# Kernel optimization log

Hardware: AMD Instinct MI355X
Metric: run time of the kernel (lower is better)

Reference implementation:

```python
import math
import jax
import jax.numpy as jnp
from jax import lax

D_MODEL = 2048
BATCH = 1
SEQ = 16384
DEPTH = 4

GRID_W = 64
CTX_LEN = 256
N_EVEN = (DEPTH + 1) // 2
N_ODD = DEPTH // 2

A_HEADS = 8
A_QK_DIM = 64
A_V_DIM = 2 * A_QK_DIM
A_QKV = A_HEADS * 2 * A_QK_DIM
B_HEADS = 8
B_HEAD_DIM = 128
B_QKV = B_HEADS * B_HEAD_DIM
WIN_R = 8
WIN_C = 16
S5_CH = 512
S5_GROUP = 16
S5_GROUPS = S5_CH // S5_GROUP
S5_STATE = 64
RET_HEADS = 12
RET_HEAD_DIM = 128
RET_WIDTH = RET_HEADS * RET_HEAD_DIM
RET_CHUNK = 128
EVEN_IN = 3 * A_QKV + 3 * B_QKV
EVEN_OUT = A_HEADS * A_V_DIM + B_QKV
ODD_IN = S5_CH + 4 * RET_WIDTH
ODD_OUT = S5_CH + RET_WIDTH
D_FF = -(-8 * D_MODEL // (3 * 256)) * 256

Q_BLOCK = 128
ROPE_BASE = 10000.0
EPS = 1e-6
NEG_INF = -1e30
F32 = jnp.float32


def rms_norm(x, w=None):
    xf = x.astype(F32)
    y = xf * lax.rsqrt(jnp.mean(xf * xf, axis=-1, keepdims=True) + EPS)
    if w is not None:
        y = y * w.astype(F32)
    return y.astype(x.dtype)


def modulate(h, shift, scale):
    return h * (1.0 + scale) + shift


def split_cols(t, sizes):
    outs, start = [], 0
    for s in sizes:
        outs.append(t[..., start:start + s])
        start += s
    return outs


def swiglu(h, w13, w2):
    a, b = jnp.split(h @ w13, 2, axis=-1)
    return (jax.nn.silu(a) * b) @ w2


def axial_rope_tables(n_tokens, dim):
    n_freq = dim // 4
    freq = ROPE_BASE ** (-jnp.arange(n_freq, dtype=F32) / n_freq)
    t = jnp.arange(n_tokens)
    row = (t // GRID_W).astype(F32)
    col = (t % GRID_W).astype(F32)
    ang = jnp.stack([row[:, None] * freq, col[:, None] * freq], axis=1)
    ang = jnp.broadcast_to(ang[:, :, None, :], (n_tokens, 2, 2, n_freq)).reshape(n_tokens, dim)
    return jnp.cos(ang), jnp.sin(ang)


def apply_axial_rope(x, cos, sin):
    shp = x.shape
    xr = x.reshape(shp[:-1] + (2, 2, shp[-1] // 4))
    rot = jnp.stack([-xr[..., 1, :], xr[..., 0, :]], axis=-2).reshape(shp)
    return (x * cos + rot * sin).astype(x.dtype)


def diff_attention(q1, q2, k1, k2, v, lam):
    b, h, nq, dqk = q1.shape
    nb = nq // Q_BLOCK
    scale = dqk ** -0.5

    def to_blocks(q):
        return jnp.moveaxis(q.reshape(b, h, nb, Q_BLOCK, dqk), 2, 0)

    def one_block(qs):
        qa, qb = qs
        s1 = jnp.einsum('bhqd,bhkd->bhqk', qa, k1).astype(F32) * scale
        s2 = jnp.einsum('bhqd,bhkd->bhqk', qb, k2).astype(F32) * scale
        p = jax.nn.softmax(s1, axis=-1) - lam * jax.nn.softmax(s2, axis=-1)
        return jnp.einsum('bhqk,bhkd->bhqd', p.astype(v.dtype), v)

    o = lax.map(one_block, (to_blocks(q1), to_blocks(q2)))
    return jnp.moveaxis(o, 0, 2).reshape(b, h, nq, v.shape[-1])


def softmax_attention(q, k, v):
    s = jnp.einsum('bhqd,bhkd->bhqk', q, k).astype(F32) * (q.shape[-1] ** -0.5)
    return jnp.einsum('bhqk,bhkd->bhqd', jax.nn.softmax(s, axis=-1).astype(v.dtype), v)


def neighborhood_attention(q, k, v, k_ctx, v_ctx, rpb):
    bsz, nh, n, dh = q.shape
    rows = n // GRID_W
    wr = min(WIN_R, rows)
    scale = dh ** -0.5
    qg = q.reshape(bsz, nh, rows, GRID_W, dh)
    kg = k.reshape(bsz, nh, rows, GRID_W, dh)
    vg = v.reshape(bsz, nh, rows, GRID_W, dh)
    r = jnp.arange(rows)
    r0 = jnp.clip(r - wr // 2, 0, rows - wr)
    ridx = r0[:, None] + jnp.arange(wr)[None, :]
    kw = kg[:, :, ridx].reshape(bsz, nh, rows, wr * GRID_W, dh)
    vw = vg[:, :, ridx].reshape(bsz, nh, rows, wr * GRID_W, dh)
    j = jnp.arange(GRID_W)
    c0 = jnp.clip(j - WIN_C // 2, 0, GRID_W - WIN_C)
    col_ok = (j[None, :] >= c0[:, None]) & (j[None, :] < c0[:, None] + WIN_C)
    col_ok = jnp.broadcast_to(col_ok[:, None, :], (GRID_W, wr, GRID_W)).reshape(GRID_W, wr * GRID_W)
    drow = ridx - r[:, None] + (WIN_R - 1)
    dcol = jnp.clip(j[None, :] - j[:, None] + (WIN_C - 1), 0, 2 * WIN_C - 2)
    bias = rpb.astype(F32)[:, drow][:, :, :, dcol]
    bias = bias.transpose(0, 1, 3, 2, 4).reshape(nh, rows, GRID_W, wr * GRID_W)
    s_loc = jnp.einsum('bhrqd,bhrkd->bhrqk', qg, kw).astype(F32) * scale + bias
    s_loc = jnp.where(col_ok, s_loc, NEG_INF)
    s_ctx = jnp.einsum('bhrqd,bhkd->bhrqk', qg, k_ctx).astype(F32) * scale
    p = jax.nn.softmax(jnp.concatenate([s_loc, s_ctx], axis=-1), axis=-1).astype(v.dtype)
    n_loc = wr * GRID_W
    o = (jnp.einsum('bhrqk,bhrkd->bhrqd', p[..., :n_loc], vw)
         + jnp.einsum('bhrqk,bhkd->bhrqd', p[..., n_loc:], v_ctx))
    return o.reshape(bsz, nh, n, dh)


def even_mixer(h, hc, w_in, w_out, lq1, lk1, lq2, lk2, subln_w, rpb, lambda_init,
               rope_cos, rope_sin, compute_ctx):
    sizes = [A_QKV] * 3 + [B_QKV] * 3
    qa, ka, va, qb, kb, vb = split_cols(h @ w_in, sizes)
    qac, kac, vac, qbc, kbc, vbc = split_cols(hc @ w_in, sizes)

    def a_qk(t):
        return t.reshape(t.shape[0], t.shape[1], A_HEADS, 2, A_QK_DIM).transpose(0, 2, 3, 1, 4)

    def heads(t, nh):
        return t.reshape(t.shape[0], t.shape[1], nh, -1).transpose(0, 2, 1, 3)

    def merge(o):
        return o.transpose(0, 2, 1, 3).reshape(o.shape[0], o.shape[2], -1)

    def a_out(o):
        return merge(rms_norm(o, subln_w) * (1.0 - lambda_init))

    lam = (jnp.exp(jnp.sum(lq1.astype(F32) * lk1.astype(F32)))
           - jnp.exp(jnp.sum(lq2.astype(F32) * lk2.astype(F32))) + lambda_init)
    q_a = apply_axial_rope(a_qk(qa), rope_cos, rope_sin)
    k_a = apply_axial_rope(a_qk(ka), rope_cos, rope_sin)
    q_ac, k_ac, v_ac = a_qk(qac), a_qk(kac), heads(vac, A_HEADS)
    k1 = jnp.concatenate([k_ac[:, :, 0], k_a[:, :, 0]], axis=2)
    k2 = jnp.concatenate([k_ac[:, :, 1], k_a[:, :, 1]], axis=2)
    v_all = jnp.concatenate([v_ac, heads(va, A_HEADS)], axis=2)
    o_a = a_out(diff_attention(q_a[:, :, 0], q_a[:, :, 1], k1, k2, v_all, lam))
    k_bc, v_bc = heads(kbc, B_HEADS), heads(vbc, B_HEADS)
    o_b = merge(neighborhood_attention(heads(qb, B_HEADS), heads(kb, B_HEADS), heads(vb, B_HEADS),
                                       k_bc, v_bc, rpb))
    y = jnp.concatenate([o_a, o_b], axis=-1).astype(h.dtype) @ w_out
    if not compute_ctx:
        return y, None
    o_ac = a_out(diff_attention(q_ac[:, :, 0], q_ac[:, :, 1], k_ac[:, :, 0], k_ac[:, :, 1], v_ac, lam))
    o_bc = merge(softmax_attention(heads(qbc, B_HEADS), k_bc, v_bc))
    yc = jnp.concatenate([o_ac, o_bc], axis=-1).astype(hc.dtype) @ w_out
    return y, yc


def s5_discretize(lam_re, lam_im, b_re, b_im, log_step):
    lr, li = lam_re.astype(F32), lam_im.astype(F32)
    dt = jnp.exp(log_step.astype(F32))[:, None]
    mag = jnp.exp(lr * dt)
    ar, ai = mag * jnp.cos(li * dt), mag * jnp.sin(li * dt)
    den = lr * lr + li * li
    nr, ni = ar - 1.0, ai
    fr = (nr * lr + ni * li) / den
    fi = (ni * lr - nr * li) / den
    br_, bi_ = b_re.astype(F32), b_im.astype(F32)
    bbr = fr[..., None] * br_ - fi[..., None] * bi_
    bbi = fr[..., None] * bi_ + fi[..., None] * br_
    return ar, ai, bbr, bbi


def _linear_recurrence_op(e1, e2):
    a1r, a1i, b1r, b1i = e1
    a2r, a2i, b2r, b2i = e2
    return (a1r * a2r - a1i * a2i, a1r * a2i + a1i * a2r,
            a2r * b1r - a2i * b1i + b2r, a2r * b1i + a2i * b1r + b2i)


def s5_scan(u, ar, ai, bbr, bbi, h0, reverse):
    xr = jnp.einsum('bngc,gpc->bngp', u, bbr)
    xi = jnp.einsum('bngc,gpc->bngp', u, bbi)
    if h0 is not None:
        h0r, h0i = h0
        pos = -1 if reverse else 0
        xr = xr.at[:, pos].add(ar * h0r - ai * h0i)
        xi = xi.at[:, pos].add(ar * h0i + ai * h0r)
    a_r = jnp.broadcast_to(ar, xr.shape)
    a_i = jnp.broadcast_to(ai, xr.shape)
    _, _, hr, hi = lax.associative_scan(_linear_recurrence_op, (a_r, a_i, xr, xi), axis=1, reverse=reverse)
    return hr, hi


def s5_readout(hr, hi, c_re, c_im):
    return jnp.einsum('bngp,gcp->bngc', hr, c_re) - jnp.einsum('bngp,gcp->bngc', hi, c_im)


def s5_glu(y, w_glu):
    y = jax.nn.gelu(y.reshape(y.shape[0], y.shape[1], S5_CH))
    return y * jax.nn.sigmoid(y @ w_glu.astype(F32))


def s5_mixer(u, uc, lam_re, lam_im, b_re, b_im, c_re, c_im, log_step, d_skip, w_glu, compute_ctx):
    def groups(t):
        return t.astype(F32).reshape(t.shape[0], t.shape[1], S5_GROUPS, S5_GROUP)

    ug, ucg = groups(u), groups(uc)
    d = d_skip.astype(F32).reshape(S5_GROUPS, S5_GROUP)
    y = ug * d
    yc = ucg * d if compute_ctx else None
    for direction, reverse in ((0, False), (1, True)):
        ar, ai, bbr, bbi = s5_discretize(lam_re[direction], lam_im[direction], b_re[direction],
                                         b_im[direction], log_step[direction])
        cr, ci = c_re[direction].astype(F32), c_im[direction].astype(F32)
        hcr, hci = s5_scan(ucg, ar, ai, bbr, bbi, None, reverse)
        end = 0 if reverse else -1
        hr, hi = s5_scan(ug, ar, ai, bbr, bbi, (hcr[:, end], hci[:, end]), reverse)
        y = y + s5_readout(hr, hi, cr, ci)
        if compute_ctx:
            yc = yc + s5_readout(hcr, hci, cr, ci)
    out = s5_glu(y, w_glu).astype(u.dtype)
    if not compute_ctx:
        return out, None
    return out, s5_glu(yc, w_glu).astype(uc.dtype)


def retention_chunkwise(q, k, v, log_g, s0):
    b, h, n, d = q.shape
    nc = n // RET_CHUNK
    idx = jnp.arange(RET_CHUNK, dtype=F32)
    diff = idx[:, None] - idx[None, :]
    intra = jnp.where(diff >= 0, jnp.exp(log_g[:, None, None] * jnp.maximum(diff, 0.0)), 0.0)
    q_dec = jnp.exp(log_g[:, None] * (idx + 1.0))[:, :, None]
    k_dec = jnp.exp(log_g[:, None] * (RET_CHUNK - 1.0 - idx))[:, :, None]
    c_dec = jnp.exp(log_g * RET_CHUNK)[:, None, None]

    def chunks(t):
        return jnp.moveaxis(t.reshape(b, h, nc, RET_CHUNK, t.shape[-1]), 2, 0)
# ... rest of the reference not shown
```

## Files before the change

### kernel.hip

```cpp
#include <hip/hip_runtime.h>
#include <cstdio>
#include <cstdint>

#define LAS __attribute__((address_space(3)))
#define GAS __attribute__((address_space(1)))
typedef unsigned short bf16_t;
typedef short bf16x8 __attribute__((ext_vector_type(8)));
typedef short s16x4 __attribute__((ext_vector_type(4)));
typedef float f32x2 __attribute__((ext_vector_type(2)));
typedef float f32x4 __attribute__((ext_vector_type(4)));
typedef float f32x16 __attribute__((ext_vector_type(16)));
typedef unsigned u32x2 __attribute__((ext_vector_type(2)));
typedef unsigned u32x4 __attribute__((ext_vector_type(4)));

typedef _Float16 h16;
typedef _Float16 h16x8 __attribute__((ext_vector_type(8)));
typedef _Float16 h16x4 __attribute__((ext_vector_type(4)));
typedef float f32x8 __attribute__((ext_vector_type(8)));
__device__ __forceinline__ void ld8h(const h16* p, f32x4& a, f32x4& b) { const h16x8 h = *(const h16x8*)p; const f32x8 f = __builtin_convertvector(h, f32x8); a = (f32x4){f[0], f[1], f[2], f[3]}; b = (f32x4){f[4], f[5], f[6], f[7]}; }
__device__ __forceinline__ void st8h(h16* p, const f32x4 a, const f32x4 b) { const f32x8 f = {a.x, a.y, a.z, a.w, b.x, b.y, b.z, b.w}; *(h16x8*)p = __builtin_convertvector(f, h16x8); }
constexpr int DM = 2048, SEQ = 16384, NCTX = 256, NT = SEQ + NCTX;
constexpr int DFF = 5632, LDP = 6144;
constexpr int NIN_E = 6144, NIN_O = 6656;
constexpr float LOG2E = 1.4426950408889634f;
constexpr float EPS = 1e-6f;

constexpr size_t MiB = 1u << 20;
constexpr size_t WS_CTL = 0, CTL_ZERO_BYTES = 1 * MiB;
constexpr size_t WS_MOD = 1 * MiB;
constexpr size_t WS_ROPE = WS_MOD + 512 * 1024;
constexpr size_t WS_LAM = WS_ROPE + 64 * 1024;
constexpr size_t WS_WIN = 2 * MiB;
constexpr size_t WS_WOUT = WS_WIN + 4 * 26 * MiB;
constexpr size_t WS_W13 = WS_WOUT + 4 * 8 * MiB;
constexpr size_t WS_W2 = WS_W13 + 4 * 44 * MiB;
constexpr size_t WS_XW = WS_W2 + 4 * 22 * MiB;
constexpr size_t WS_H = WS_XW + 130 * MiB;
constexpr size_t WS_PROJ = WS_H + 65 * MiB;
constexpr size_t WS_MIX = WS_PROJ + 195 * MiB;
constexpr size_t WS_U = WS_MIX + 65 * MiB;
constexpr size_t WS_Y2 = WS_U + 33 * MiB;
constexpr size_t WS_OR = WS_Y2 + 65 * MiB;
constexpr size_t WS_O1 = WS_OR + 195 * MiB;
constexpr size_t WS_UC = WS_O1 + 65 * MiB;
constexpr size_t WS_A2 = WS_UC + 20 * MiB;
constexpr size_t WS_E = WS_A2 + 40 * MiB;
constexpr size_t WS_YG = WS_E + 40 * MiB;
constexpr size_t WS_W1T = WS_YG + 17 * MiB;
constexpr size_t WS_W2T = WS_W1T + 8 * MiB;
constexpr size_t WS_WGT = WS_W2T + 16 * MiB;
constexpr size_t WS_END = WS_WGT + 1 * MiB;
static_assert((size_t)NT * DM * 4 <= 130 * MiB && (size_t)NT * LDP * 2 <= 195 * MiB && (size_t)NT * 1536 * 4 * 2 <= 195 * MiB, "ws map");

constexpr int CW_BAR = 4096, BAR_STRIDE = 4096, CW_KM = 131072;

constexpr int RING_BYTES = 131072;
constexpr int LDSCTL_OFF = RING_BYTES, MISC_OFF = LDSCTL_OFF + 320;
constexpr int LDS_BYTES = 147456;

__device__ __forceinline__ float bf2f(unsigned short b) { return __uint_as_float((unsigned)b << 16); }
__device__ __forceinline__ unsigned cvt_pk_bf16(float lo, float hi) { unsigned r; asm volatile("v_cvt_pk_bf16_f32 %0, %1, %2" : "=v"(r) : "v"(lo), "v"(hi)); return r; }
template <int M> __device__ __forceinline__ float swz_xor(float v) { return __int_as_float(__builtin_amdgcn_ds_swizzle(__float_as_int(v), (M << 10) | 0x1f)); }
__device__ __forceinline__ float half_sum32(float v) { v += swz_xor<1>(v); v += swz_xor<2>(v); v += swz_xor<4>(v); v += swz_xor<8>(v); v += swz_xor<16>(v); return v; }
__device__ __forceinline__ float wave_sum(float v) {
    v = half_sum32(v);
    auto rr = __builtin_amdgcn_permlane32_swap(__float_as_uint(v), __float_as_uint(v), false, false);
    return __uint_as_float(rr[0]) + __uint_as_float(rr[1]);
}
__device__ __forceinline__ float wave_max(float v) {
    v = fmaxf(v, swz_xor<1>(v)); v = fmaxf(v, swz_xor<2>(v)); v = fmaxf(v, swz_xor<4>(v)); v = fmaxf(v, swz_xor<8>(v)); v = fmaxf(v, swz_xor<16>(v));
    auto rr = __builtin_amdgcn_permlane32_swap(__float_as_uint(v), __float_as_uint(v), false, false);
    return fmaxf(__uint_as_float(rr[0]), __uint_as_float(rr[1]));
}
__device__ __forceinline__ float xor32(float v, int hi) { auto rr = __builtin_amdgcn_permlane32_swap(__float_as_uint(v), __float_as_uint(v), false, false); return __uint_as_float(hi ? rr[0] : rr[1]); }
__device__ __forceinline__ float silu_f(float x) { return x / (1.f + __expf(-x)); }
__device__ __forceinline__ int lane_now() { int l; asm volatile("v_mbcnt_lo_u32_b32 %0, -1, 0\n\tv_mbcnt_hi_u32_b32 %0, -1, %0" : "=v"(l)); return l; }
#define LDS_WAIT() asm volatile("s_waitcnt lgkmcnt(0)" ::: "memory")
#define VM_WAIT() asm volatile("s_waitcnt vmcnt(0)" ::: "memory")

namespace pg8 {
constexpr int BM = 256, BK = 64, HALF = 128, HTB = HALF * BK * 2, STAGE_BYTES = 8 * HTB, NXCD = 8, WGM = 8;
__host__ __device__ __forceinline__ int lds_byte(int r, int c) { const int st = (r >> 4) * 2 + (c >> 5), rr = r & 15, cc = c & 31, ob = rr * 64 + cc * 2; return st * 1024 + (ob ^ (((ob >> 9) & 1) << 5)); }
__host__ __device__ __forceinline__ void stage_rc(int b, int& R, int& C) { const int st = b / 1024, sb = b % 1024, swz = sb ^ (((sb >> 9) & 1) << 5); R = (st >> 1) * 16 + swz / 64; C = (st & 1) * 32 + (swz % 64) / 2; }
__host__ __device__ __forceinline__ int perm32(int rho) { const int n = rho >> 4, i = rho & 15; return 8 * (i >> 2) + 4 * n + (i & 3); }

struct Unit { int pm, pn, kt0, ntu; };
struct Gemm { const bf16_t* A; const bf16_t* Bt; int M, N, K, lda, ldb; };
// ... 853 lines not shown
struct Frame {
    LAS unsigned char* lds; char* ldsg;
    int wave, vcu, G, gw, NGW;
};

template <int MODE>
__device__ __forceinline__ void transpose_item(const float* __restrict__ W, int K, int N, bf16_t* __restrict__ WT, LAS float* scr, int item, int lane) {
    const int nblk = N / 32, kb = item / nblk, nb = item % nblk, k0 = 64 * kb, n0 = 32 * nb;
#pragma unroll 8
    for (int i = 0; i < 32; ++i) { const int kk = 2 * i + (lane >> 5); scr[kk * 33 + (lane & 31)] = W[(size_t)(k0 + kk) * N + n0 + (lane & 31)]; }
    LDS_WAIT(); asm volatile("" ::: "memory");
    int d0;
    if (MODE == 1) { const int half = n0 >= DFF ? 1 : 0, j0 = n0 - half * DFF; d0 = (j0 >> 7) * 256 + half * 128 + (j0 & 127); } else d0 = n0;
    const int c = lane & 7;
#pragma unroll
    for (int j = 0; j < 4; ++j) { const int n = (lane >> 3) + 8 * j; const LAS float* s = scr + (8 * c) * 33 + n;
        u32x4 o; o.x = cvt_pk_bf16(s[0 * 33], s[1 * 33]); o.y = cvt_pk_bf16(s[2 * 33], s[3 * 33]); o.z = cvt_pk_bf16(s[4 * 33], s[5 * 33]); o.w = cvt_pk_bf16(s[6 * 33], s[7 * 33]);
        *(u32x4*)(WT + (size_t)(d0 + n) * K + k0 + 8 * c) = o; }
    LDS_WAIT(); asm volatile("" ::: "memory");
}

struct Args { const float* in[31]; float* out; unsigned char* ws; int ph_lo, ph_hi, li, pad; };
enum { I_X = 0, I_C, I_CTX, I_CCTX, I_ADAW, I_ADAB, I_N1W, I_N2W, I_W13, I_W2, I_EWIN, I_EWOUT, I_LQ1, I_LK1, I_LQ2, I_LK2, I_SUBLN, I_RPB,
       I_OWIN, I_OWOUT, I_LAMRE, I_LAMIM, I_BRE, I_BIM, I_CRE, I_CIM, I_LOGSTEP, I_S5D, I_WGLU, I_DECAY, I_FNW };
constexpr int PH_PER_LAYER = 10, P_FINAL = 1 + 4 * PH_PER_LAYER, NPHASE = P_FINAL + 1;

typedef __attribute__((address_space(4))) const unsigned char* kaptr_t;
__device__ __forceinline__ const float* ldin(int i) {
    kaptr_t ka = (kaptr_t)__builtin_amdgcn_kernarg_segment_ptr();
    unsigned off = (unsigned)i * 8u; asm volatile("" : "+s"(off));
    const unsigned long long pv = *(const unsigned long long __attribute__((address_space(4)))*)(ka + off);
    return (const float*)(const GAS float*)pv;
}

constexpr int IT_IN_E = 32 * (NIN_E / 32), IT_IN_O = 32 * (NIN_O / 32), IT_OUT = 32 * 64, IT_13 = 32 * (2 * DFF / 32), IT_2 = (DFF / 64) * 64;
constexpr int IT_LAYER_E = IT_IN_E + IT_OUT + IT_13 + IT_2, IT_LAYER_O = IT_IN_O + IT_OUT + IT_13 + IT_2;
constexpr int IT_TR = 2 * IT_LAYER_E + 2 * IT_LAYER_O;
#ifndef CV_P0
#define CV_P0 61900
#endif
#ifndef CV_P1
#define CV_P1 68900
#endif
#ifndef CV_P2
#define CV_P2 75400
#endif
#ifndef CV_P3
#define CV_P3 78400
#endif
#ifndef CV_P4
#define CV_P4 84900
#endif
#ifndef CV_P5
#define CV_P5 91900
#endif
#ifndef CV_P6
#define CV_P6 98400
#endif
__device__ __forceinline__ int cv_bound(int t) { return t <= 0 ? CV_P0 : t == 1 ? CV_P1 : t == 2 ? CV_P2 : t == 3 ? CV_P3 : t == 4 ? CV_P4 : t == 5 ? CV_P5 : t == 6 ? CV_P6 : IT_TR; }
static_assert(CV_P0 >= IT_IN_E + IT_OUT, "layer 0 in/out weights are needed right after the prologue");
static_assert(CV_P1 >= IT_LAYER_E && CV_P2 >= IT_LAYER_E + IT_IN_O + IT_OUT && CV_P3 >= IT_LAYER_E + IT_LAYER_O, "conversion deadline (layers 0/1)");
static_assert(CV_P4 >= IT_LAYER_E + IT_LAYER_O + IT_IN_E + IT_OUT && CV_P5 >= 2 * IT_LAYER_E + IT_LAYER_O && CV_P6 >= 2 * IT_LAYER_E + IT_LAYER_O + IT_IN_O + IT_OUT, "conversion deadline (layers 2/3)");
static_assert(CV_P0 <= CV_P1 && CV_P1 <= CV_P2 && CV_P2 <= CV_P3 && CV_P3 <= CV_P4 && CV_P4 <= CV_P5 && CV_P5 <= CV_P6 && CV_P6 <= IT_TR, "monotone");
__device__ __forceinline__ void conv_item(int r, unsigned char* ws, LAS float* scr, int plane) {
    const int pair = r / (IT_LAYER_E + IT_LAYER_O); r -= pair * (IT_LAYER_E + IT_LAYER_O);
    int L, odd; if (r < IT_LAYER_E) { L = 2 * pair; odd = 0; } else { L = 2 * pair + 1; odd = 1; r -= IT_LAYER_E; }
    const int itin = odd ? IT_IN_O : IT_IN_E, nin = odd ? NIN_O : NIN_E;
    if (r < itin) { const float* W = odd ? ldin(I_OWIN) + (size_t)pair * DM * NIN_O : ldin(I_EWIN) + (size_t)pair * DM * NIN_E;
        transpose_item<0>(W, DM, nin, (bf16_t*)(ws + WS_WIN + (size_t)L * 26 * MiB), scr, r, plane); return; } r -= itin;
    if (r < IT_OUT) { const float* W = (odd ? ldin(I_OWOUT) : ldin(I_EWOUT)) + (size_t)pair * DM * DM;
        transpose_item<0>(W, DM, DM, (bf16_t*)(ws + WS_WOUT + (size_t)L * 8 * MiB), scr, r, plane); return; } r -= IT_OUT;
    if (r < IT_13) { transpose_item<1>(ldin(I_W13) + (size_t)L * DM * 2 * DFF, DM, 2 * DFF, (bf16_t*)(ws + WS_W13 + (size_t)L * 44 * MiB), scr, r, plane); return; } r -= IT_13;
    transpose_item<0>(ldin(I_W2) + (size_t)L * DFF * DM, DFF, DM, (bf16_t*)(ws + WS_W2 + (size_t)L * 22 * MiB), scr, r, plane);
}
__global__ void __launch_bounds__(512, 2) fwd(Args args) {
    extern __shared__ __attribute__((aligned(16))) unsigned char lds_raw[];
    Frame F;
    F.lds = (LAS unsigned char*)lds_raw; F.ldsg = (char*)lds_raw;
    F.wave = __builtin_amdgcn_readfirstlane((int)threadIdx.x >> 6);
    F.G = gridDim.x; { const int bx = blockIdx.x; F.vcu = (F.G % 8 == 0) ? (bx % 8) * (F.G / 8) + bx / 8 : bx; }
    F.gw = F.vcu * 8 + F.wave; F.NGW = F.G * 8;
    unsigned char* ws = (unsigned char*)ldin(32);
    unsigned* ctl = (unsigned*)(ws + WS_CTL);
    for (int u = threadIdx.x; u < (LDS_BYTES - LDSCTL_OFF) / 4; u += 512) ((LAS unsigned*)(F.lds + LDSCTL_OFF))[u] = 0u;
    __syncthreads();
    const int lo = args.ph_lo, hi = args.ph_hi;
    volatile LAS unsigned* MISC = (volatile LAS unsigned*)(F.lds + MISC_OFF);
    XcdBarrier bar; bar.bar = ctl + CW_BAR + args.li * BAR_STRIDE; bar.x = 0; bar.st = nullptr;
    if (hi - lo > 1) bar = xcd_barrier_post(ctl + CW_BAR + args.li * BAR_STRIDE, MISC + 8);
#define IN(k) (lo <= (k) && (k) < hi)
#define SEAM(k) do { if (IN(k) && IN((k) + 1)) xcd_barrier(bar); } while (0)

#define TAIL_CONV(nwg_, t_) do { const int nbusy_ = (nwg_) % pG; const int lo_ = cv_bound(t_), hi_ = cv_bound((t_) + 1); \
        if ((int)blockIdx.x >= nbusy_ && lo_ < hi_) { asm volatile("s_waitcnt vmcnt(0) lgkmcnt(0)" ::: "memory"); __syncthreads(); LAS float* scr_ = (LAS float*)(F.lds + pwave * 16384); const int nidle_ = pG - nbusy_; \
            for (int it = lo_ + ((int)blockIdx.x - nbusy_) * 8 + pwave; it < hi_; it += nidle_ * 8) conv_item(it, wsp, scr_, plane); } } while (0)
#define MOD ((float*)(wsp + WS_MOD))
#define ROPE ((float*)(wsp + WS_ROPE))
#define LAMV ((float*)(wsp + WS_LAM))
#define XW ((h16*)(wsp + WS_XW))
#define Hb ((bf16_t*)(wsp + WS_H))
#define PROJ ((bf16_t*)(wsp + WS_PROJ))
#define ACT ((bf16_t*)(wsp + WS_PROJ))
#define MIX ((bf16_t*)(wsp + WS_MIX))
#define Ub ((float*)(wsp + WS_U))
#define Y2 ((float*)(wsp + WS_Y2))
#define ORb ((float*)(wsp + WS_OR))
#define O1 ((float*)(wsp + WS_O1))
#define KVb ((h16*)(wsp + WS_OR))
#define SINb ((bf16_t*)(wsp + WS_OR + 100 * MiB))
#define UCb ((bf16_t*)(wsp + WS_UC))
#define A2b ((bf16_t*)(wsp + WS_A2))
#define Eb ((float*)(wsp + WS_E))
#define YGb ((bf16_t*)(wsp + WS_YG))
#define W1Tb ((bf16_t*)(wsp + WS_W1T))
#define W2Tb ((bf16_t*)(wsp + WS_W2T))
#define WGTb ((bf16_t*)(wsp + WS_WGT))
#define SLAB ((float*)(wsp + WS_O1))
#define modL (MOD + (size_t)(L * 2) * 12288)
#define PH_BEGIN unsigned long long wsi_ = (unsigned long long)ws; asm volatile("" : "+s"(wsi_)); unsigned char* wsp = (unsigned char*)(GAS unsigned char*)wsi_; \
    int pG = F.G, pvcu = F.vcu, pwave = F.wave; asm volatile("" : "+s"(pG), "+s"(pvcu), "+s"(pwave)); const int pgw = pvcu * 8 + pwave, pNGW = pG * 8; (void)pgw; (void)pNGW; \
    const int plane = lane_now(); const int ptid = pwave * 64 + plane; (void)ptid;

    if (IN(0)) { PH_BEGIN
        {
            const float* cv = ldin(I_C); const float* ccv = ldin(I_CCTX);
            LAS f32x4* red = (LAS f32x4*)F.lds;
            const int jc = ptid & 31, kq = ptid >> 5;
            for (int it = blockIdx.x; it < 4 * 96; it += pG) {
// ... 57 lines not shown
                    }
                }
                if (ptid < 128) {
                    const int dir = ptid >> 6, p = ptid & 63;
                    const int pg = (jl2 * 2 + dir) * 32 + g;
                    const float dt = expf(ldin(I_LOGSTEP)[pg]);
                    const float lr = ldin(I_LAMRE)[pg * 64 + p], li = ldin(I_LAMIM)[pg * 64 + p];
                    const float mag = expf(lr * dt); float sn, cs; sincosf(li * dt, &sn, &cs);
                    const float ar = mag * cs, ai = mag * sn, den = lr * lr + li * li, nr = ar - 1.f, ni = ai;
                    const float fr = (nr * lr + ni * li) / den, fi = (ni * lr - nr * li) / den;
                    float pr[17], pi[17]; pr[0] = 1.f; pi[0] = 0.f;
#pragma unroll
                    for (int q = 1; q < 17; ++q) { pr[q] = pr[q - 1] * ar - pi[q - 1] * ai; pi[q] = pr[q - 1] * ai + pi[q - 1] * ar; }
                    bf16_t* W1r = W1Tb + (size_t)((jl2 * 32 + g) * 256 + dir * 128 + 2 * p) * 256;
                    const float* bre = ldin(I_BRE) + (size_t)(pg * 64 + p) * 16; const float* bim = ldin(I_BIM) + (size_t)(pg * 64 + p) * 16;
#pragma unroll
                    for (int c = 0; c < 16; ++c) { const float br = bre[c], bi = bim[c]; const float bbr = fr * br - fi * bi, bbi = fr * bi + fi * br;
#pragma unroll
                        for (int t = 0; t < 16; ++t) { const float per = dir ? pr[t] : pr[15 - t], pei = dir ? pi[t] : pi[15 - t]; const float vr = per * bbr - pei * bbi, vi = per * bbi + pei * bbr;
                            W1r[t * 16 + c] = (bf16_t)(cvt_pk_bf16(vr, 0.f) & 0xffffu); W1r[256 + t * 16 + c] = (bf16_t)(cvt_pk_bf16(vi, 0.f) & 0xffffu); } }
                    bf16_t* W2 = W2Tb + (size_t)((jl2 * 32 + g) * 256) * 512 + 256 + dir * 128 + 2 * p;
                    const float* cre = ldin(I_CRE) + (size_t)(pg * 16) * 64 + p; const float* cim = ldin(I_CIM) + (size_t)(pg * 16) * 64 + p;
#pragma unroll
                    for (int cp = 0; cp < 16; ++cp) { const float cr = cre[cp * 64], ci = cim[cp * 64];
#pragma unroll
                        for (int t = 0; t < 16; ++t) { const float per = dir ? pr[16 - t] : pr[t + 1], pei = dir ? pi[16 - t] : pi[t + 1]; const float zr = cr * per - ci * pei, zi = cr * pei + ci * per;
                            *(unsigned*)(W2 + (size_t)(t * 16 + cp) * 512) = cvt_pk_bf16(zr, -zi); } }
                }
                __syncthreads();
            }
        }
        {
            LAS float* scr = (LAS float*)(F.lds + pwave * 16384);
            constexpr int IT_ROPE = 64, IT_XW = NCTX, IT_LAM = 1, IT_WG = 2 * 128;
            constexpr int IT_ALL = CV_P0 + IT_ROPE + IT_XW + IT_LAM + IT_WG;
            for (int it = pgw; it < IT_ALL; it += pNGW) {
                int r = it;
                if (r < CV_P0) { conv_item(r, ws, scr, plane); continue; }
                r += IT_TR - CV_P0;
                r -= IT_TR;
                if (r < IT_ROPE) { const int idx = r * 64 + plane, pos = idx >> 4, f = idx & 15;
                    const float freq = powf(10000.f, -(float)f / 16.f); const float ang = (float)pos * freq; float sn, cs; sincosf(ang, &sn, &cs);
                    ROPE[idx * 2] = cs; ROPE[idx * 2 + 1] = sn; continue; }
                r -= IT_ROPE;
                if (r < IT_XW) { const float* src = ldin(I_CTX) + (size_t)r * DM;
#pragma unroll
                    for (int j = 0; j < 4; ++j) { const int c = 8 * (plane + 64 * j); st8h(XW + (size_t)r * DM + c, *(const f32x4*)(src + c), *(const f32x4*)(src + c + 4)); }
                    continue; }
                r -= IT_XW;
                if (r >= IT_LAM) { r -= IT_LAM; const int j2 = r >> 7; transpose_item<0>(ldin(I_WGLU) + (size_t)j2 * 512 * 512, 512, 512, WGTb + (size_t)j2 * 512 * 512, scr, r & 127, plane); continue; }
                {
                    for (int je = 0; je < 2; ++je) {
                        const float a = wave_sum(ldin(I_LQ1)[je * 64 + plane] * ldin(I_LK1)[je * 64 + plane]);
                        const float b = wave_sum(ldin(I_LQ2)[je * 64 + plane] * ldin(I_LK2)[je * 64 + plane]);
                        const float li = 0.8f - 0.6f * expf(-0.3f * (float)(2 * je));
                        if (plane == 0) { LAMV[je * 2] = expf(a) - expf(b) + li; LAMV[je * 2 + 1] = 1.f - li; }
                    }
                }
            }
        }
    }
    SEAM(0);

    for (int L = 0; L < 4; ++L) {
        const int pb = 1 + L * PH_PER_LAYER;
        const bool odd = (L & 1) != 0; const int jl = L >> 1;
#define NORM_LOAD(F32_, n_, r_) do { const int nl_ = min((n_), NT - 1); \
            if (F32_) { const float* p_ = xin + (size_t)(nl_ - NCTX) * DM + 8 * plane; _Pragma("unroll") for (int j = 0; j < 4; ++j) { r_[2 * j] = *(const u32x4*)(p_ + 512 * j); r_[2 * j + 1] = *(const u32x4*)(p_ + 512 * j + 4); } } \
            else { const h16* p_ = XW + (size_t)nl_ * DM + 8 * plane; _Pragma("unroll") for (int j = 0; j < 4; ++j) r_[j] = *(const u32x4*)(p_ + 512 * j); } } while (0)
#define NORM_CVT(F32_, r_, v_) do { if (F32_) { _Pragma("unroll") for (int j = 0; j < 8; ++j) v_[j] = __builtin_bit_cast(f32x4, r_[(F32_) ? j : 0]); } \
            else { _Pragma("unroll") for (int j = 0; j < 4; ++j) { const f32x8 f_ = __builtin_convertvector(__builtin_bit_cast(h16x8, r_[j]), f32x8); v_[2 * j] = (f32x4){f_[0], f_[1], f_[2], f_[3]}; v_[2 * j + 1] = (f32x4){f_[4], f_[5], f_[6], f_[7]}; } } } while (0)
#define NORM_LATENT(which, F32_) do { int n = NCTX + pgw; \
// ... 24 lines not shown
                    const int col = 4 * ptid; \
                    const h16x4 hx = *(const h16x4*)(XW + (size_t)r * DM + col); \
                    f32x4 a = __builtin_convertvector(hx, f32x4); \
                    if (nparts > 0) { f32x4 s[11]; const float* sp = SLAB + (size_t)r * DM + col; \
                        _Pragma("unroll") for (int pp = 0; pp < 8; ++pp) s[pp] = *(const f32x4*)(sp + (size_t)pp * NCTX * DM); \
                        _Pragma("unroll") for (int pp = 8; pp < 11; ++pp) s[pp] = *(const f32x4*)(sp + (size_t)(nparts > 8 ? pp : 0) * NCTX * DM); \
                        _Pragma("unroll") for (int pp = 0; pp < 8; ++pp) a = a + s[pp]; \
                        if (nparts > 8) a = a + ((s[8] + s[9]) + s[10]); \
                        *(h16x4*)(XW + (size_t)r * DM + col) = __builtin_convertvector(a, h16x4); } \
                    const float ps = wave_sum((a.x * a.x + a.y * a.y) + (a.z * a.z + a.w * a.w)); \
                    if (plane == 0) red[pwave] = ps; \
                    const float* mv = modL + 12288; const float* shp = mv + ((which) ? 3 : 0) * DM; const float* scp = mv + ((which) ? 4 : 1) * DM; \
                    const f32x4 w4 = *(const f32x4*)(nw + col), s4 = *(const f32x4*)(scp + col), h4 = *(const f32x4*)(shp + col); \
                    __syncthreads(); \
                    const float tot = ((red[0] + red[1]) + (red[2] + red[3])) + ((red[4] + red[5]) + (red[6] + red[7])); \
                    const float rstd = rsqrtf(tot * (1.f / DM) + EPS); \
                    const f32x4 y = a * rstd * w4 * (s4 + 1.f) + h4; \
                    u32x2 pk; pk.x = cvt_pk_bf16(y.x, y.y); pk.y = cvt_pk_bf16(y.z, y.w); \
                    *(u32x2*)(Hb + (size_t)r * DM + col) = pk; \
                    __syncthreads(); \
                } } \
              \
            if (xin != nullptr) NORM_LATENT(which, 1); else NORM_LATENT(which, 0); } while (0)

        if (IN(pb + 0)) { NORM_PHASE(0); }
        SEAM(pb + 0);

        if (IN(pb + 1)) { PH_BEGIN
            if (!odd) {
                pg8::Gemm g{Hb, (const bf16_t*)(ws + WS_WIN + (size_t)L * 26 * MiB), NT, NIN_E, DM, DM, DM};
                pg8::StaticOrder S; S.init(NT / 256, NIN_E / 256, pG, (int)blockIdx.x, 0);
                pg8::EpiEvenIn E{PROJ, ROPE, ctl + CW_KM + jl * 32};
                pg8::gemm_phase<pg8::EpiEvenIn, pg8::StaticOrder, true, true>(F.lds, g, S, E, pwave);
                TAIL_CONV(S.nwg, 2 * L);

            } else {
                pg8::Gemm g{Hb, (const bf16_t*)(ws + WS_WIN + (size_t)L * 26 * MiB), NT, NIN_O, DM, DM, DM};
                pg8::StaticOrder S; S.init(NT / 256, NIN_O / 256, pG, (int)blockIdx.x, 0);
                pg8::EpiOddIn2 E{PROJ, UCb, A2b};
                pg8::gemm_phase<pg8::EpiOddIn2, pg8::StaticOrder, true, true>(F.lds, g, S, E, pwave);
                TAIL_CONV(S.nwg, 2 * L);

            }
        }
        SEAM(pb + 1);

        {
        if (IN(pb + 2)) { PH_BEGIN
            if (!odd) {
                const float lam = LAMV[jl * 2], omli = LAMV[jl * 2 + 1];
                const float* subln = ldin(I_SUBLN) + jl * 128;
                for (int ui = pvcu; ui < 520; ui += pG) {
                    int h, row0, seq;
                    if (ui < 512) { h = ui >> 6; row0 = NCTX + (ui & 63) * 256; seq = NT; } else { h = ui - 512; row0 = 0; seq = NCTX; }
                    const float* kmp = (const float*)(ctl + CW_KM) + (jl * 8 + h) * 4;
                    da::diff_unit(PROJ, h, row0, seq, kmp[0] + kmp[1], kmp[2] + kmp[3], lam, omli, subln, O1, MIX, F.ldsg, pwave);
                }
                __syncthreads();
                for (int ui = pvcu; ui < 520; ui += pG) {
                    int h, qb; if (ui < 512) { h = ui >> 6; qb = ui & 63; } else { h = ui - 512; qb = -1; }
                    rt::na_unit(PROJ, h, qb, ldin(I_RPB) + (size_t)(jl * 8 + h) * 15 * 31, MIX, F.ldsg, pwave);
                }
            } else {
                {
                    pg8::Gemm g{UCb, W1Tb + (size_t)jl * 32 * 256 * 256, 32 * 1280, 256, 256, 256, 256};
                    pg8::BatchOrder S{160, pG, (int)blockIdx.x};
                    pg8::EpiS5E E{Eb};
                    pg8::gemm_phase<pg8::EpiS5E, pg8::BatchOrder, true, true>(F.lds, g, S, E, pwave);
                }
                for (int ui = (pvcu + pG - (20 % pG)) % pG; ui < 12 * rt::NCH; ui += pG) {
                    const int h = ui / rt::NCH, k = ui % rt::NCH;
                    const float lgf = -log1pf(expf(-ldin(I_DECAY)[(jl * 2 + 0) * 12 + h])) * LOG2E, lgr = -log1pf(expf(-ldin(I_DECAY)[(jl * 2 + 1) * 12 + h])) * LOG2E;
                    rt::kv_unit(PROJ, h, k, lgf, lgr, KVb, F.ldsg, pwave);
                }
            }
        }
        SEAM(pb + 2);

        if (odd && IN(pb + 3)) { PH_BEGIN
            for (int it = pvcu; it < 64; it += pG) {
                const int dir = it >> 5, g = it & 31, p = plane;
                const int pg = (jl * 2 + dir) * 32 + g;
                const float lr = ldin(I_LAMRE)[pg * 64 + p], li = ldin(I_LAMIM)[pg * 64 + p];
                const float dt = expf(ldin(I_LOGSTEP)[pg]);
                const float mag = expf(16.f * lr * dt); float sn, cs; sincosf(16.f * li * dt, &sn, &cs);
                const float ar = mag * cs, ai = mag * sn;
                const float* Eg = Eb + (size_t)(g * 1280) * 256 + dir * 128 + 2 * p; bf16_t* Hg = A2b + (size_t)(g * 1280) * 512 + 256 + dir * 128 + 2 * p;
                LAS f32x2* segT = (LAS f32x2*)F.lds;
                float hr = 0.f, hi2 = 0.f, pwr = 1.f, pwi = 0.f;
                const int s0 = 130 * pwave;
#define S5ROW(s_) (dir == 0 ? ((s_) < 16 ? (s_) : 240 + (s_)) : ((s_) < 16 ? 15 - (s_) : 1295 - (s_)))
                for (int b = 0; b < 5; ++b) {
// ... 62 lines not shown
                const int h = ui / rt::NCH, k = ui % rt::NCH;
                const float lgf = -log1pf(expf(-ldin(I_DECAY)[(jl * 2 + 0) * 12 + h])) * LOG2E, lgr = -log1pf(expf(-ldin(I_DECAY)[(jl * 2 + 1) * 12 + h])) * LOG2E;
                rt::out_unit(PROJ, h, k, lgf, lgr, SINb, MIX, F.ldsg, pwave);
            }
            __syncthreads();
        }
        if (odd) SEAM(pb + 4);
        if (odd && IN(pb + 5)) { PH_BEGIN
            pg8::Gemm g{YGb, WGTb + (size_t)jl * 512 * 512, NT, 512, 512, 512, 512};
            pg8::StaticOrder S; S.init(NT / 256, 2, pG, (int)blockIdx.x, 0);
            pg8::EpiGlu E{YGb, MIX};
            pg8::gemm_phase<pg8::EpiGlu, pg8::StaticOrder, true, true>(F.lds, g, S, E, pwave);
        }
        if (odd) SEAM(pb + 5);
        }

        if (IN(pb + 6)) { PH_BEGIN
            pg8::Gemm g{MIX, (const bf16_t*)(ws + WS_WOUT + (size_t)L * 8 * MiB), NT, DM, DM, DM, DM};
            pg8::SplitOrder S; S.so.init(64, DM / 256, pG, (int)blockIdx.x, 1); S.nmini = L == 3 ? 0 : 64; S.ntp = 4;
            pg8::EpiResid E{XW, L == 0 ? ldin(I_X) : nullptr, modL + 2 * DM, modL + 12288 + 2 * DM, SLAB};
            pg8::gemm_phase<pg8::EpiResid, pg8::SplitOrder, true, true>(F.lds, g, S, E, pwave);

        }
        SEAM(pb + 6);

        if (IN(pb + 7)) { NORM_PHASE(1); }
        SEAM(pb + 7);

        if (IN(pb + 8)) { PH_BEGIN
            pg8::Gemm g{Hb, (const bf16_t*)(ws + WS_W13 + (size_t)L * 44 * MiB), NT, 2 * DFF, DM, DM, DM};
            pg8::StaticOrder S; S.init(L == 3 ? 64 : 65, 2 * DFF / 256, pG, (int)blockIdx.x, L == 3 ? 1 : 0);
            pg8::EpiSwiglu E{ACT};
            pg8::gemm_phase<pg8::EpiSwiglu, pg8::StaticOrder, true, true>(F.lds, g, S, E, pwave);
            TAIL_CONV(S.nwg, 2 * L + 1);

        }
        SEAM(pb + 8);

        if (IN(pb + 9)) { PH_BEGIN
            pg8::Gemm g{ACT, (const bf16_t*)(ws + WS_W2 + (size_t)L * 22 * MiB), NT, DM, DFF, DFF, DFF};
            pg8::SplitOrder S; S.so.init(64, DM / 256, pG, (int)blockIdx.x, 1); S.nmini = L == 3 ? 0 : 88; S.ntp = 8;
            pg8::EpiResid E{XW, nullptr, modL + 5 * DM, modL + 12288 + 5 * DM, SLAB};
            pg8::gemm_phase<pg8::EpiResid, pg8::SplitOrder, true, true>(F.lds, g, S, E, pwave);

        }
        SEAM(pb + 9);
    }

    if (IN(P_FINAL)) { PH_BEGIN
        const float* fw = ldin(I_FNW);
        { const float* xin = nullptr; (void)xin;
          int n = NCTX + pgw;
          u32x4 r1[4], r2[4];
          NORM_LOAD(0, n, r1); NORM_LOAD(0, n + pNGW, r2);
          while (n < NT) {
            f32x4 v[8]; float ss = 0.f;
            NORM_CVT(0, r1, v);
#pragma unroll
            for (int j = 0; j < 4; ++j) r1[j] = r2[j];
            NORM_LOAD(0, n + 2 * pNGW, r2);
#pragma unroll
            for (int j = 0; j < 8; ++j) ss += (v[j].x * v[j].x + v[j].y * v[j].y) + (v[j].z * v[j].z + v[j].w * v[j].w);
            const float rstd = rsqrtf(wave_sum(ss) * (1.f / DM) + EPS);
            float* orow = (float*)ldin(31) + (size_t)(n - NCTX) * DM + 8 * plane;
#pragma unroll
            for (int j = 0; j < 4; ++j) { const int col = 8 * plane + 512 * j;
                *(f32x4*)(orow + 512 * j) = v[2 * j] * rstd * *(const f32x4*)(fw + col); *(f32x4*)(orow + 512 * j + 4) = v[2 * j + 1] * rstd * *(const f32x4*)(fw + col + 4); }
            n += pNGW;
          } }
    }
#undef IN
#undef SEAM
#undef NORM_PHASE
#undef NORM_LOAD
#undef TAIL_CONV
#undef NORM_CVT
#undef NORM_LATENT
#undef MOD
#undef ROPE
#undef LAMV
#undef XW
#undef Hb
#undef PROJ
#undef ACT
#undef MIX
#undef Ub
#undef Y2
#undef ORb
#undef O1
#undef KVb
#undef SINb
#undef modL
#undef SLAB
#undef UCb
#undef A2b
#undef Eb
#undef YGb
#undef W1Tb
#undef W2Tb
#undef WGTb
#undef PH_BEGIN
}

#ifndef N_LAUNCH_MODE
#define N_LAUNCH_MODE 1
#endif
extern "C" void kernel_launch(void* const* d_in, const int* in_sizes, int n_in, void* d_out, int out_size, void* d_ws, size_t ws_size, hipStream_t stream) {
    static int grid = 0;
// ... 30 lines not shown
```

Baseline: 10.74 ms.

## Convert all weights in prologue and dynamically schedule neighborhood-attention units

Removes the deferred weight-conversion scheme that hid fp32-to-bf16 transposes in idle workgroups at the tails of GEMM phases, and instead converts every layer's weights up front in the prologue. It also replaces the static round-robin assignment of neighborhood-attention units with a global atomic work counter, so workgroups pull units dynamically. The prologue grows by all of the conversion work that was previously overlapped, while dynamic scheduling may reduce load imbalance in the attention phase at the cost of extra atomics and block barriers per unit.

```diff
diff --git a/kernel.hip b/kernel.hip
--- a/kernel.hip
+++ b/kernel.hip
@@ -52,7 +52,7 @@
 constexpr size_t WS_END = WS_WGT + 1 * MiB;
 static_assert((size_t)NT * DM * 4 <= 130 * MiB && (size_t)NT * LDP * 2 <= 195 * MiB && (size_t)NT * 1536 * 4 * 2 <= 195 * MiB, "ws map");
 
-constexpr int CW_BAR = 4096, BAR_STRIDE = 4096, CW_KM = 131072;
+constexpr int CW_BAR = 4096, BAR_STRIDE = 4096, CW_KM = 131072, CW_DQ = CW_KM + 1024;
 
 constexpr int RING_BYTES = 131072;
 constexpr int LDSCTL_OFF = RING_BYTES, MISC_OFF = LDSCTL_OFF + 320;
@@ -972,47 +972,6 @@
     const unsigned long long pv = *(const unsigned long long __attribute__((address_space(4)))*)(ka + off);
     return (const float*)(const GAS float*)pv;
 }
-
-constexpr int IT_IN_E = 32 * (NIN_E / 32), IT_IN_O = 32 * (NIN_O / 32), IT_OUT = 32 * 64, IT_13 = 32 * (2 * DFF / 32), IT_2 = (DFF / 64) * 64;
-constexpr int IT_LAYER_E = IT_IN_E + IT_OUT + IT_13 + IT_2, IT_LAYER_O = IT_IN_O + IT_OUT + IT_13 + IT_2;
-constexpr int IT_TR = 2 * IT_LAYER_E + 2 * IT_LAYER_O;
-#ifndef CV_P0
-#define CV_P0 61900
-#endif
-#ifndef CV_P1
-#define CV_P1 68900
-#endif
-#ifndef CV_P2
-#define CV_P2 75400
-#endif
-#ifndef CV_P3
-#define CV_P3 78400
-#endif
-#ifndef CV_P4
-#define CV_P4 84900
-#endif
-#ifndef CV_P5
-#define CV_P5 91900
-#endif
-#ifndef CV_P6
-#define CV_P6 98400
-#endif
-__device__ __forceinline__ int cv_bound(int t) { return t <= 0 ? CV_P0 : t == 1 ? CV_P1 : t == 2 ? CV_P2 : t == 3 ? CV_P3 : t == 4 ? CV_P4 : t == 5 ? CV_P5 : t == 6 ? CV_P6 : IT_TR; }
-static_assert(CV_P0 >= IT_IN_E + IT_OUT, "layer 0 in/out weights are needed right after the prologue");
-static_assert(CV_P1 >= IT_LAYER_E && CV_P2 >= IT_LAYER_E + IT_IN_O + IT_OUT && CV_P3 >= IT_LAYER_E + IT_LAYER_O, "conversion deadline (layers 0/1)");
-static_assert(CV_P4 >= IT_LAYER_E + IT_LAYER_O + IT_IN_E + IT_OUT && CV_P5 >= 2 * IT_LAYER_E + IT_LAYER_O && CV_P6 >= 2 * IT_LAYER_E + IT_LAYER_O + IT_IN_O + IT_OUT, "conversion deadline (layers 2/3)");
-static_assert(CV_P0 <= CV_P1 && CV_P1 <= CV_P2 && CV_P2 <= CV_P3 && CV_P3 <= CV_P4 && CV_P4 <= CV_P5 && CV_P5 <= CV_P6 && CV_P6 <= IT_TR, "monotone");
-__device__ __forceinline__ void conv_item(int r, unsigned char* ws, LAS float* scr, int plane) {
-    const int pair = r / (IT_LAYER_E + IT_LAYER_O); r -= pair * (IT_LAYER_E + IT_LAYER_O);
-    int L, odd; if (r < IT_LAYER_E) { L = 2 * pair; odd = 0; } else { L = 2 * pair + 1; odd = 1; r -= IT_LAYER_E; }
-    const int itin = odd ? IT_IN_O : IT_IN_E, nin = odd ? NIN_O : NIN_E;
-    if (r < itin) { const float* W = odd ? ldin(I_OWIN) + (size_t)pair * DM * NIN_O : ldin(I_EWIN) + (size_t)pair * DM * NIN_E;
-        transpose_item<0>(W, DM, nin, (bf16_t*)(ws + WS_WIN + (size_t)L * 26 * MiB), scr, r, plane); return; } r -= itin;
-    if (r < IT_OUT) { const float* W = (odd ? ldin(I_OWOUT) : ldin(I_EWOUT)) + (size_t)pair * DM * DM;
-        transpose_item<0>(W, DM, DM, (bf16_t*)(ws + WS_WOUT + (size_t)L * 8 * MiB), scr, r, plane); return; } r -= IT_OUT;
-    if (r < IT_13) { transpose_item<1>(ldin(I_W13) + (size_t)L * DM * 2 * DFF, DM, 2 * DFF, (bf16_t*)(ws + WS_W13 + (size_t)L * 44 * MiB), scr, r, plane); return; } r -= IT_13;
-    transpose_item<0>(ldin(I_W2) + (size_t)L * DFF * DM, DFF, DM, (bf16_t*)(ws + WS_W2 + (size_t)L * 22 * MiB), scr, r, plane);
-}
 __global__ void __launch_bounds__(512, 2) fwd(Args args) {
     extern __shared__ __attribute__((aligned(16))) unsigned char lds_raw[];
     Frame F;
@@ -1031,9 +990,6 @@
 #define IN(k) (lo <= (k) && (k) < hi)
 #define SEAM(k) do { if (IN(k) && IN((k) + 1)) xcd_barrier(bar); } while (0)
 
-#define TAIL_CONV(nwg_, t_) do { const int nbusy_ = (nwg_) % pG; const int lo_ = cv_bound(t_), hi_ = cv_bound((t_) + 1); \
-        if ((int)blockIdx.x >= nbusy_ && lo_ < hi_) { asm volatile("s_waitcnt vmcnt(0) lgkmcnt(0)" ::: "memory"); __syncthreads(); LAS float* scr_ = (LAS float*)(F.lds + pwave * 16384); const int nidle_ = pG - nbusy_; \
-            for (int it = lo_ + ((int)blockIdx.x - nbusy_) * 8 + pwave; it < hi_; it += nidle_ * 8) conv_item(it, wsp, scr_, plane); } } while (0)
 #define MOD ((float*)(wsp + WS_MOD))
 #define ROPE ((float*)(wsp + WS_ROPE))
 #define LAMV ((float*)(wsp + WS_LAM))
@@ -1157,12 +1113,24 @@
         }
         {
             LAS float* scr = (LAS float*)(F.lds + pwave * 16384);
+            constexpr int IT_IN_E = 32 * (NIN_E / 32), IT_IN_O = 32 * (NIN_O / 32), IT_OUT = 32 * 64, IT_13 = 32 * (2 * DFF / 32), IT_2 = (DFF / 64) * 64;
+            constexpr int IT_LAYER_E = IT_IN_E + IT_OUT + IT_13 + IT_2, IT_LAYER_O = IT_IN_O + IT_OUT + IT_13 + IT_2;
+            constexpr int IT_TR = 2 * IT_LAYER_E + 2 * IT_LAYER_O;
             constexpr int IT_ROPE = 64, IT_XW = NCTX, IT_LAM = 1, IT_WG = 2 * 128;
-            constexpr int IT_ALL = CV_P0 + IT_ROPE + IT_XW + IT_LAM + IT_WG;
+            constexpr int IT_ALL = IT_TR + IT_ROPE + IT_XW + IT_LAM + IT_WG;
             for (int it = pgw; it < IT_ALL; it += pNGW) {
                 int r = it;
-                if (r < CV_P0) { conv_item(r, ws, scr, plane); continue; }
-                r += IT_TR - CV_P0;
+                if (r < IT_TR) {
+                    const int pair = r / (IT_LAYER_E + IT_LAYER_O); r -= pair * (IT_LAYER_E + IT_LAYER_O);
+                    int L, odd; if (r < IT_LAYER_E) { L = 2 * pair; odd = 0; } else { L = 2 * pair + 1; odd = 1; r -= IT_LAYER_E; }
+                    const int itin = odd ? IT_IN_O : IT_IN_E, nin = odd ? NIN_O : NIN_E;
+                    if (r < itin) { const float* W = odd ? ldin(I_OWIN) + (size_t)pair * DM * NIN_O : ldin(I_EWIN) + (size_t)pair * DM * NIN_E;
+                        transpose_item<0>(W, DM, nin, (bf16_t*)(ws + WS_WIN + (size_t)L * 26 * MiB), scr, r, plane); continue; } r -= itin;
+                    if (r < IT_OUT) { const float* W = (odd ? ldin(I_OWOUT) : ldin(I_EWOUT)) + (size_t)pair * DM * DM;
+                        transpose_item<0>(W, DM, DM, (bf16_t*)(ws + WS_WOUT + (size_t)L * 8 * MiB), scr, r, plane); continue; } r -= IT_OUT;
+                    if (r < IT_13) { transpose_item<1>(ldin(I_W13) + (size_t)L * DM * 2 * DFF, DM, 2 * DFF, (bf16_t*)(ws + WS_W13 + (size_t)L * 44 * MiB), scr, r, plane); continue; } r -= IT_13;
+                    transpose_item<0>(ldin(I_W2) + (size_t)L * DFF * DM, DFF, DM, (bf16_t*)(ws + WS_W2 + (size_t)L * 22 * MiB), scr, r, plane); continue;
+                }
                 r -= IT_TR;
                 if (r < IT_ROPE) { const int idx = r * 64 + plane, pos = idx >> 4, f = idx & 15;
                     const float freq = powf(10000.f, -(float)f / 16.f); const float ang = (float)pos * freq; float sn, cs; sincosf(ang, &sn, &cs);
@@ -1253,14 +1221,12 @@
                 pg8::StaticOrder S; S.init(NT / 256, NIN_E / 256, pG, (int)blockIdx.x, 0);
                 pg8::EpiEvenIn E{PROJ, ROPE, ctl + CW_KM + jl * 32};
                 pg8::gemm_phase<pg8::EpiEvenIn, pg8::StaticOrder, true, true>(F.lds, g, S, E, pwave);
-                TAIL_CONV(S.nwg, 2 * L);
 
             } else {
                 pg8::Gemm g{Hb, (const bf16_t*)(ws + WS_WIN + (size_t)L * 26 * MiB), NT, NIN_O, DM, DM, DM};
                 pg8::StaticOrder S; S.init(NT / 256, NIN_O / 256, pG, (int)blockIdx.x, 0);
                 pg8::EpiOddIn2 E{PROJ, UCb, A2b};
                 pg8::gemm_phase<pg8::EpiOddIn2, pg8::StaticOrder, true, true>(F.lds, g, S, E, pwave);
-                TAIL_CONV(S.nwg, 2 * L);
 
             }
         }
@@ -1277,8 +1243,12 @@
                     const float* kmp = (const float*)(ctl + CW_KM) + (jl * 8 + h) * 4;
                     da::diff_unit(PROJ, h, row0, seq, kmp[0] + kmp[1], kmp[2] + kmp[3], lam, omli, subln, O1, MIX, F.ldsg, pwave);
                 }
-                __syncthreads();
-                for (int ui = pvcu; ui < 520; ui += pG) {
+                for (;;) {
+                    __syncthreads();
+                    if (ptid == 0) MISC[2] = __hip_atomic_fetch_add(ctl + CW_DQ + jl * 32, 1u, __ATOMIC_RELAXED, __HIP_MEMORY_SCOPE_AGENT);
+                    __syncthreads();
+                    const int ui = (int)MISC[2];
+                    if (ui >= 520) break;
                     int h, qb; if (ui < 512) { h = ui >> 6; qb = ui & 63; } else { h = ui - 512; qb = -1; }
                     rt::na_unit(PROJ, h, qb, ldin(I_RPB) + (size_t)(jl * 8 + h) * 15 * 31, MIX, F.ldsg, pwave);
                 }
@@ -1407,7 +1377,6 @@
             pg8::StaticOrder S; S.init(L == 3 ? 64 : 65, 2 * DFF / 256, pG, (int)blockIdx.x, L == 3 ? 1 : 0);
             pg8::EpiSwiglu E{ACT};
             pg8::gemm_phase<pg8::EpiSwiglu, pg8::StaticOrder, true, true>(F.lds, g, S, E, pwave);
-            TAIL_CONV(S.nwg, 2 * L + 1);
 
         }
         SEAM(pb + 8);
@@ -1448,7 +1417,6 @@
 #undef SEAM
 #undef NORM_PHASE
 #undef NORM_LOAD
-#undef TAIL_CONV
 #undef NORM_CVT
 #undef NORM_LATENT
 #undef MOD
```

Result: no change. 10.72 ms (-0.1%).
